# Optimization experiments

Hardware: AMD Instinct MI355X
Metric: run time of the kernel (lower is better)

## Reference

```python
"""One layer of a Griffin-style parallel hybrid decoder trunk (causal), plus final RMSNorm.

Inputs:
  x: (BATCH, SEQ, D_MODEL) residual stream
  p: (DEPTH, BATCH, SEQ, PLE_DIM) per-layer input embeddings
  parameters stacked over a leading DEPTH axis (final norm gain unstacked)
Output: (BATCH, SEQ, D_MODEL)

Per layer:
  h = RMSNorm(x)
  [u_x | u_g | q | k | v | g_lru | g_att] = h @ W_in          (one combined projection)
  recurrent branch: RG-LRU(causal depthwise conv4(u_x)) * gelu(u_g)
  attention branch: stick-breaking attention(q, k, v), strictly causal, no positions
  m = sigmoid(g_lru) * (y_lru @ W_br_lru) + sigmoid(g_att) * (y_att @ W_br_att)
  x = x + m @ W_out
  x = x + relu(RMSNorm(x) @ W_up)^2 @ W_down
  x = x + sigmoid(RMSNorm(x) @ W_pg) * (p[l] @ W_ple)
"""
import jax, jax.numpy as jnp
from jax import lax
import numpy as np

D_MODEL = 1024
BATCH = 2
SEQ = 8192
DEPTH = 1

LRU_WIDTH = D_MODEL
LRU_BLOCKS = 16
LRU_BLOCK_W = LRU_WIDTH // LRU_BLOCKS
LRU_C = 8.0
CONV_W = 4
ATT_HEADS = 16
ATT_HEAD_DIM = 64
ATT_WIDTH = ATT_HEADS * ATT_HEAD_DIM
Q_BLOCK = 128
D_FF = 4 * D_MODEL
PLE_DIM = 256
NORM_EPS = 1e-6

IN_SPLITS = [LRU_WIDTH, LRU_WIDTH, ATT_WIDTH, ATT_WIDTH, ATT_WIDTH, D_MODEL, D_MODEL]
IN_WIDTH = sum(IN_SPLITS)


def rmsnorm(x, g):
    x32 = x.astype(jnp.float32)
    y = x32 * lax.rsqrt(jnp.mean(x32 * x32, axis=-1, keepdims=True) + NORM_EPS)
    return (y * g.astype(jnp.float32)).astype(x.dtype)


def causal_depthwise_conv(x, w, b):
    S = x.shape[1]
    xp = jnp.pad(x, ((0, 0), (CONV_W - 1, 0), (0, 0)))
    y = b
    for k in range(CONV_W):
        y = y + w[k] * xp[:, k:k + S]
    return y


def rg_lru(x, w_r, b_r, w_i, b_i, lam):
    B, S, W = x.shape
    xb = x.reshape(B, S, LRU_BLOCKS, LRU_BLOCK_W)
    r = jax.nn.sigmoid((jnp.einsum('bsnc,ncd->bsnd', xb, w_r).reshape(B, S, W) + b_r).astype(jnp.float32))
    i = jax.nn.sigmoid((jnp.einsum('bsnc,ncd->bsnd', xb, w_i).reshape(B, S, W) + b_i).astype(jnp.float32))
    log_a = -LRU_C * r * jax.nn.softplus(-lam.astype(jnp.float32))
    a = jnp.exp(log_a)
    mult = jnp.sqrt(-jnp.expm1(2.0 * log_a))
    u = mult * (i * x.astype(jnp.float32))

    def combine(left, right):
        a_l, u_l = left
        a_r, u_r = right
        return a_l * a_r, a_r * u_l + u_r

    _, h = lax.associative_scan(combine, (a, u), axis=1)
    return h.astype(x.dtype)


def stick_breaking_attention(q, k, v):
    B, H, S, Dh = q.shape
    n_blk = S // Q_BLOCK
    scale = Dh ** -0.5
    q_blocks = q.reshape(B, H, n_blk, Q_BLOCK, Dh).transpose(2, 0, 1, 3, 4)
    key_pos = jnp.arange(S)

    def one_block(args):
        q_blk, blk = args
        z = jnp.einsum('bhqd,bhkd->bhqk', q_blk, k).astype(jnp.float32) * scale
        q_pos = blk * Q_BLOCK + jnp.arange(Q_BLOCK)
        causal = key_pos[None, :] < q_pos[:, None]
        log_1m = jnp.where(causal, jax.nn.log_sigmoid(-z), 0.0)
        suffix = lax.cumsum(log_1m, axis=3, reverse=True) - log_1m
        att = jnp.where(causal, jnp.exp(jax.nn.log_sigmoid(z) + suffix), 0.0)
        return jnp.einsum('bhqk,bhkd->bhqd', att.astype(v.dtype), v)

    out = lax.map(one_block, (q_blocks, jnp.arange(n_blk)))
    return out.transpose(1, 2, 0, 3, 4).reshape(B, H, S, Dh)


def setup_inputs(seed: int = 0) -> dict:
    key = jax.random.key(seed)
    ks = jax.random.split(key, 24)
    f32 = jnp.float32

    def nrm(k, shape, fan_in):
        return jax.random.normal(k, shape, f32) * (fan_in ** -0.5)

    def gain(k, shape):
        return 1.0 + 0.02 * jax.random.normal(k, shape, f32)

    u = jax.random.uniform(ks[10], (DEPTH, LRU_WIDTH), f32, 0.9, 0.999)
    a0 = u ** (1.0 / LRU_C)
    lam = jnp.log(a0) - jnp.log1p(-a0)
    return {
        'x': jax.random.normal(ks[0], (BATCH, SEQ, D_MODEL), f32),
        'p': jax.random.normal(ks[1], (DEPTH, BATCH, SEQ, PLE_DIM), f32),
        'norm_mix_g': gain(ks[2], (DEPTH, D_MODEL)),
        'w_in': nrm(ks[3], (DEPTH, D_MODEL, IN_WIDTH), D_MODEL),
        'conv_w': nrm(ks[4], (DEPTH, CONV_W, LRU_WIDTH), CONV_W),
        'conv_b': 0.02 * jax.random.normal(ks[5], (DEPTH, LRU_WIDTH), f32),
        'w_rgate': nrm(ks[6], (DEPTH, LRU_BLOCKS, LRU_BLOCK_W, LRU_BLOCK_W), LRU_BLOCK_W),
        'b_rgate': 0.02 * jax.random.normal(ks[7], (DEPTH, LRU_WIDTH), f32),
        'w_igate': nrm(ks[8], (DEPTH, LRU_BLOCKS, LRU_BLOCK_W, LRU_BLOCK_W), LRU_BLOCK_W),
        'b_igate': 0.02 * jax.random.normal(ks[9], (DEPTH, LRU_WIDTH), f32),
        'lru_lambda': lam,
        'w_br_lru': nrm(ks[11], (DEPTH, LRU_WIDTH, D_MODEL), LRU_WIDTH),
        'w_br_att': nrm(ks[12], (DEPTH, ATT_WIDTH, D_MODEL), ATT_WIDTH),
        'w_out': nrm(ks[13], (DEPTH, D_MODEL, D_MODEL), D_MODEL),
        'norm_mlp_g': gain(ks[14], (DEPTH, D_MODEL)),
        'w_mlp_up': nrm(ks[15], (DEPTH, D_MODEL, D_FF), D_MODEL),
        'w_mlp_down': nrm(ks[16], (DEPTH, D_FF, D_MODEL), D_FF),
        'norm_ple_g': gain(ks[17], (DEPTH, D_MODEL)),
        'w_ple_gate': nrm(ks[18], (DEPTH, D_MODEL, D_MODEL), D_MODEL),
        'w_ple': nrm(ks[19], (DEPTH, PLE_DIM, D_MODEL), PLE_DIM),
        'norm_final_g': gain(ks[20], (D_MODEL,)),
    }


def reference(x, p, norm_mix_g, w_in, conv_w, conv_b, w_rgate, b_rgate, w_igate, b_igate,
              lru_lambda, w_br_lru, w_br_att, w_out, norm_mlp_g, w_mlp_up, w_mlp_down,
              norm_ple_g, w_ple_gate, w_ple, norm_final_g):
    B, S, _ = x.shape
    split_idx = [int(s) for s in np.cumsum(IN_SPLITS)[:-1]]
    for l in range(DEPTH):
        h = rmsnorm(x, norm_mix_g[l])
        proj = h @ w_in[l]
        u_x, u_g, q, k, v, g_lru, g_att = jnp.split(proj, split_idx, axis=-1)

        c = causal_depthwise_conv(u_x, conv_w[l], conv_b[l])
        y_lru = rg_lru(c, w_rgate[l], b_rgate[l], w_igate[l], b_igate[l], lru_lambda[l]) * jax.nn.gelu(u_g)

        to_heads = lambda t: t.reshape(B, S, ATT_HEADS, ATT_HEAD_DIM).transpose(0, 2, 1, 3)
        y_att = stick_breaking_attention(to_heads(q), to_heads(k), to_heads(v))
        y_att = y_att.transpose(0, 2, 1, 3).reshape(B, S, ATT_WIDTH)

        merged = jax.nn.sigmoid(g_lru) * (y_lru @ w_br_lru[l]) + jax.nn.sigmoid(g_att) * (y_att @ w_br_att[l])
        x = x + merged @ w_out[l]

        h2 = rmsnorm(x, norm_mlp_g[l])
        x = x + jnp.square(jax.nn.relu(h2 @ w_mlp_up[l])) @ w_mlp_down[l]

        h3 = rmsnorm(x, norm_ple_g[l])
        x = x + jax.nn.sigmoid(h3 @ w_ple_gate[l]) * (p[l] @ w_ple[l])
    return rmsnorm(x, norm_final_g)
```

## Files before the change

### kernel.hip

```cpp
#include <hip/hip_runtime.h>
#include <hip/hip_cooperative_groups.h>
#include <cstdio>
#include <cstdint>
namespace cg = cooperative_groups;

#ifndef MK_PER_PHASE
#define MK_PER_PHASE 0
#endif

namespace pg8 {
#define PG8_LAS __attribute__((address_space(3)))
typedef unsigned short bf16_t;
typedef short bf16x8 __attribute__((ext_vector_type(8)));
typedef float f32x4 __attribute__((ext_vector_type(4)));
typedef unsigned u32x4 __attribute__((ext_vector_type(4)));
constexpr int BM = 256, BK = 64, HALF = 128, HTB = HALF * BK * 2  , STAGE_BYTES = 8 * HTB, NXCD = 8, WGM = 4;

__host__ __device__ __forceinline__ int lds_byte(int r, int c) { const int st = (r >> 4) * 2 + (c >> 5), rr = r & 15, cc = c & 31, ob = rr * 64 + cc * 2; return st * 1024 + (ob ^ (((ob >> 9) & 1) << 5)); }
__host__ __device__ __forceinline__ void stage_rc(int b, int& R, int& C) { const int st = b / 1024, sb = b % 1024, swz = sb ^ (((sb >> 9) & 1) << 5); R = (st >> 1) * 16 + swz / 64; C = (st & 1) * 32 + (swz % 64) / 2; }
__host__ __device__ __forceinline__ int perm32(int rho) { const int n = rho >> 4, i = rho & 15; return 8 * (i >> 2) + 4 * n + (i & 3); }

struct Unit { const char* A; const char* B; int pm, pn, kind; };

__device__ __forceinline__ void swz_tile(int wgid, int nM, int nN, int& pm, int& pn) {
    const int nwg = nM * nN;
    { const int q = nwg / NXCD, r = nwg % NXCD, xcd = wgid % NXCD, off = wgid / NXCD; wgid = (xcd < r ? xcd * (q + 1) : r * (q + 1) + (xcd - r) * q) + off; }
    const int nig = WGM * nN, gid = wgid / nig, fm = gid * WGM, gsz = (nM - fm) < WGM ? (nM - fm) : WGM;
    pm = fm + ((wgid % nig) % gsz); pn = (wgid % nig) / gsz;
}
struct Sched2 {
    const char *A0, *B0, *A1, *B1; int nM0, nN0, nM1, nN1, mode, G, c; size_t tstep;
    __device__ __forceinline__ bool next(int i, Unit& u) const {
        int pm, pn;
        if (mode == 0) {
            const int L = i * G + c, n0 = nM0 * nN0;
            if (L < n0) { swz_tile(L, nM0, nN0, pm, pn); u.pm = pm; u.pn = pn; u.kind = 0; u.A = A0 + (size_t)pm * tstep; u.B = B0 + (size_t)pn * tstep; return true; }
            const int L1 = L - n0; if (L1 >= nM1 * nN1) return false;
            swz_tile(L1, nM1, nN1, pm, pn); u.pm = pm; u.pn = pn; u.kind = 1; u.A = A1 + (size_t)pm * tstep; u.B = B1 + (size_t)pn * tstep; return true;
        } else {
            const int T = (i >> 1) * G + c; if (T >= nM0 * nN0) return false;
            swz_tile(T, nM0, nN0, pm, pn); u.pm = pm; u.pn = pn; u.kind = i & 1;
            u.A = ((i & 1) ? A1 : A0) + (size_t)pm * tstep; u.B = ((i & 1) ? B1 : B0) + (size_t)pn * tstep; return true;
        }
    }
};

template <class Epi, class Sched, bool ALIGN_EPI = false, bool SP2 = false>
__device__ __forceinline__ void gemm_phase(PG8_LAS unsigned char* lds, const int K, const Sched& S, const Epi& E) {
    int tid_ = threadIdx.x; asm volatile("" : "+v"(tid_));
    const int tid = tid_, wid = __builtin_amdgcn_readfirstlane(tid >> 6), lane = tid & 63, wr = wid >> 2, wc = wid & 3, fr = lane & 15, fq = lane >> 4;
    const int nt = K / BK;
    unsigned voffA[2], voffB[2];
#pragma unroll
    for (int i = 0; i < 2; ++i) { int R, C; stage_rc(tid * 16 + i * 8192, R, C); const int Rb = Epi::PERM ? ((R & ~31) + perm32(R & 31)) : R;
        voffA[i] = (unsigned)(R * K + C) * 2u; voffB[i] = (unsigned)(Rb * K + C) * 2u; }
    const size_t kstep = (size_t)(BK * 2);
    const size_t hstep = (size_t)HALF * K * 2;
    const unsigned ldsw = (unsigned)wid * 1024u;
    const int aoff = lds_byte(wr * 64 + fr, fq * 8), boff = lds_byte(wc * 32 + fr, fq * 8);
#define PG8_SA(b, h) (((b) * 2 + (h)) * HTB)
#define PG8_SB(b, h) ((4 + (b) * 2 + (h)) * HTB)
#define PG8_STAGE(bufoff, gbase, voff) do { _Pragma("unroll") for (int _i = 0; _i < 2; ++_i) \
        __builtin_amdgcn_global_load_lds((const unsigned*)((const char*)(gbase) + (voff)[_i]), (PG8_LAS unsigned*)(lds + (bufoff) + ldsw + _i * 8192), 16, 0, 0); } while (0)
#define PG8_LDA(dst, b, h) do { _Pragma("unroll") for (int m = 0; m < 4; ++m) _Pragma("unroll") for (int k = 0; k < 2; ++k) dst[m][k] = *(const PG8_LAS bf16x8*)(lds + PG8_SA(b, h) + aoff + m * 2048 + k * 1024); } while (0)
#define PG8_LDB(dst, b, h) do { _Pragma("unroll") for (int n = 0; n < 2; ++n) _Pragma("unroll") for (int k = 0; k < 2; ++k) dst[n][k] = *(const PG8_LAS bf16x8*)(lds + PG8_SB(b, h) + boff + n * 2048 + k * 1024); } while (0)
#define PG8_MMA(ai, bj, At, Bt) do { __builtin_amdgcn_s_setprio(1); _Pragma("unroll") for (int m = 0; m < 4; ++m) _Pragma("unroll") for (int n = 0; n < 2; ++n) _Pragma("unroll") for (int k = 0; k < 2; ++k) \
        acc[ai][bj][m][n] = __builtin_amdgcn_mfma_f32_16x16x32_bf16(Bt[n][k], At[m][k], acc[ai][bj][m][n], 0, 0, 0); __builtin_amdgcn_s_setprio(0); } while (0)
#define PG8_WAIT_V(n) asm volatile("s_waitcnt vmcnt(" #n ")" ::: "memory")
#define PG8_WAIT_L(n) asm volatile("s_waitcnt lgkmcnt(" #n ")" ::: "memory")
#define PG8_BAR __builtin_amdgcn_s_barrier()
#define PG8_SCHED __builtin_amdgcn_sched_barrier(0)
    Unit cur, nxt; int ui = 0;
    if (!S.next(0, cur)) return;
    f32x4 acc[2][2][4][2];
#pragma unroll
    for (int a = 0; a < 2; ++a)
#pragma unroll
        for (int b = 0; b < 2; ++b)
#pragma unroll
            for (int m = 0; m < 4; ++m)
#pragma unroll
                for (int n = 0; n < 2; ++n) acc[a][b][m][n] = (f32x4){0.f, 0.f, 0.f, 0.f};
    bf16x8 At[4][2], B0[2][2], B1[2][2];
    const char* cA = cur.A; const char* cB = cur.B;
    if constexpr (SP2) {
        PG8_STAGE(PG8_SB(0, 0), cB, voffB); PG8_STAGE(PG8_SB(0, 1), cB + hstep, voffB); PG8_STAGE(PG8_SA(0, 0), cA, voffA); PG8_STAGE(PG8_SA(0, 1), cA + hstep, voffA);
        if (wr == 1) PG8_BAR;
        PG8_WAIT_V(2); PG8_BAR;
        PG8_STAGE(PG8_SB(1, 0), cB + kstep, voffB); PG8_STAGE(PG8_SA(1, 0), cA + kstep, voffA); PG8_STAGE(PG8_SB(1, 1), cB + hstep + kstep, voffB);
        PG8_WAIT_V(6); PG8_BAR;
// ... 51 lines not shown
#pragma unroll
                for (int m = 0; m < 4; ++m)
#pragma unroll
                    for (int n = 0; n < 2; ++n) acc[a][b][m][n] = (f32x4){0.f, 0.f, 0.f, 0.f};
        }
        cur = nxt; cA = nA; cB = nB; ++ui;
        if constexpr (ALIGN_EPI) { if (wr == 1) PG8_BAR; }
    }
    PG8_WAIT_V(0);
    if constexpr (!ALIGN_EPI) { if (wr == 0) PG8_BAR; }
    PG8_BAR;
#undef PG8_SA
#undef PG8_SB
#undef PG8_STAGE
#undef PG8_LDA
#undef PG8_LDB
#undef PG8_MMA
#undef PG8_WAIT_V
#undef PG8_WAIT_L
#undef PG8_BAR
#undef PG8_SCHED
}}

constexpr int NB = 2, SEQ = 8192, DM = 1024, MT = NB * SEQ, NH = 16, HD = 64, FF = 4096, PLE = 256, NIN = 7168, NMAIN = 6144;
constexpr float EPS = 1e-6f, LOG2E = 1.4426950408889634f, LN2 = 0.6931471805599453f;
constexpr int NWAVES = 8, NPHASE = 10;
constexpr int LDS_BYTES = 151552;

constexpr size_t MiB = 1u << 20;
constexpr size_t WS_KMAX = 0, WS_AGG = 1 * MiB, WS_SS1 = 2 * MiB, WS_SS2 = 3 * MiB, WS_SS3 = 4 * MiB, WS_WGF = 5 * MiB, WS_BAR = 6 * MiB, BAR_BYTES = 16384;
constexpr size_t WS_WIN = 8 * MiB, WS_WBRL = 22 * MiB, WS_WBRA = 24 * MiB, WS_WOUT = 26 * MiB, WS_WUP = 28 * MiB, WS_WDN = 36 * MiB, WS_WPG = 44 * MiB, WS_WPLE = 46 * MiB;
constexpr size_t WS_PB = 48 * MiB;
constexpr size_t WS_XN = 56 * MiB;
constexpr size_t WS_UX = 88 * MiB;
constexpr size_t WS_UG = 120 * MiB;
constexpr size_t WS_Q = 152 * MiB;
constexpr size_t WS_K = 184 * MiB;
constexpr size_t WS_VT = 216 * MiB;
constexpr size_t WS_END = 248 * MiB;

#define LAS __attribute__((address_space(3)))
typedef unsigned short bf16_t;
typedef short bf16x8 __attribute__((ext_vector_type(8)));
typedef float f32x4 __attribute__((ext_vector_type(4)));
typedef float f32x16 __attribute__((ext_vector_type(16)));
typedef unsigned u32x4 __attribute__((ext_vector_type(4)));
typedef unsigned u32x2 __attribute__((ext_vector_type(2)));
typedef float f32x2_t __attribute__((ext_vector_type(2)));
typedef __bf16 bf16x2_t __attribute__((ext_vector_type(2)));

__device__ __forceinline__ unsigned cvt_pk(float lo, float hi) { f32x2_t v = {lo, hi}; bf16x2_t b = __builtin_convertvector(v, bf16x2_t); return __builtin_bit_cast(unsigned, b); }
__device__ __forceinline__ float bflo(unsigned w) { return __builtin_bit_cast(float, w << 16); }
__device__ __forceinline__ float bfhi(unsigned w) { return __builtin_bit_cast(float, w & 0xffff0000u); }
__device__ __forceinline__ float fsigmoid(float v) { return __builtin_amdgcn_rcpf(1.f + __builtin_amdgcn_exp2f(-LOG2E * v)); }
__device__ __forceinline__ float gelu_tanh(float v) { const float y = 1.5957691216057308f * (v + 0.044715f * v * v * v); return v * fsigmoid(y); }
// ... 102 lines not shown
        }
        const int sec = u.pn >> 2, cs = colt - sec * 1024;
        bf16_t* base = sec == 0 ? UX : sec == 1 ? UG : sec == 2 ? Q : sec == 3 ? K : sec == 4 ? GL : GA;
#pragma unroll
        for (int ai = 0; ai < 2; ++ai)
#pragma unroll
            for (int m = 0; m < 4; ++m) { bf16_t* rowp = base + (size_t)(row0 + ai * 128 + m * 16) * DM + cs;
#pragma unroll
                for (int bj = 0; bj < 2; ++bj) { f32x4 v0 = acc[ai][bj][m][0], v1 = acc[ai][bj][m][1];
                    if (sec == 1) {
#pragma unroll
                        for (int e = 0; e < 4; ++e) { v0[e] = gelu_tanh(v0[e]); v1[e] = gelu_tanh(v1[e]); }
                    } else if (sec == 2) { v0 = v0 * 0.125f; v1 = v1 * 0.125f; }
                    else if (sec >= 4) {
#pragma unroll
                        for (int e = 0; e < 4; ++e) { v0[e] = fsigmoid(v0[e]); v1[e] = fsigmoid(v1[e]); }
                    }
                    const u32x4 w = pack8(v0, v1);
                    *(u32x4*)(rowp + bj * 128) = w;
} }
    }
};

struct EpiBr {
    static constexpr bool PERM = true;
    bf16_t* MG; const bf16_t* GL; const bf16_t* GA;
    __device__ __forceinline__ bool keep(const pg8::Unit& u) const { return u.kind == 0; }
    __device__ __forceinline__ void operator()(f32x4 (&acc)[2][2][4][2], const pg8::Unit& u, int wr, int wc, int fr, int fq) const {
        const int row0 = u.pm * 256 + wr * 64 + fr, colt = u.pn * 256 + wc * 32 + 8 * fq;
#pragma unroll
        for (int ai = 0; ai < 2; ++ai) {
            u32x4 gav[4][2], glv[4][2];
#pragma unroll
            for (int m = 0; m < 4; ++m)
#pragma unroll
                for (int bj = 0; bj < 2; ++bj) { const size_t o = (size_t)(row0 + ai * 128 + m * 16) * DM + colt + bj * 128;
                    gav[m][bj] = *(const u32x4*)(GA + o); glv[m][bj] = u.kind == 0 ? *(const u32x4*)(GL + o) : gav[m][bj]; }
            __builtin_amdgcn_sched_barrier(0);
#pragma unroll
            for (int m = 0; m < 4; ++m)
#pragma unroll
                for (int bj = 0; bj < 2; ++bj) { const size_t o = (size_t)(row0 + ai * 128 + m * 16) * DM + colt + bj * 128;
                    const u32x4 ga = gav[m][bj];
                    float a8[8] = {bflo(ga.x), bfhi(ga.x), bflo(ga.y), bfhi(ga.y), bflo(ga.z), bfhi(ga.z), bflo(ga.w), bfhi(ga.w)};
#pragma unroll
                    for (int e = 0; e < 8; ++e) a8[e] = fmaxf(a8[e], 1e-30f);
                    if (u.kind == 0) { const u32x4 gl = glv[m][bj];
                        const float l8[8] = {bflo(gl.x), bfhi(gl.x), bflo(gl.y), bfhi(gl.y), bflo(gl.z), bfhi(gl.z), bflo(gl.w), bfhi(gl.w)};
#pragma unroll
                        for (int e = 0; e < 4; ++e) { acc[ai][bj][m][0][e] *= l8[e] * __builtin_amdgcn_rcpf(a8[e]); acc[ai][bj][m][1][e] *= l8[4 + e] * __builtin_amdgcn_rcpf(a8[4 + e]); }
                    } else { f32x4 v0 = acc[ai][bj][m][0], v1 = acc[ai][bj][m][1];
#pragma unroll
                        for (int e = 0; e < 4; ++e) { v0[e] *= a8[e]; v1[e] *= a8[4 + e]; }
                        *(u32x4*)(MG + o) = pack8(v0, v1); } }
            __builtin_amdgcn_sched_barrier(0); }
    }
};

template <bool IN_BF16>
struct EpiRes {
    static constexpr bool PERM = true;
    __device__ __forceinline__ bool keep(const pg8::Unit&) const { return false; }
    const void* xin; bf16_t* xb; float* ss;
    __device__ __forceinline__ void operator()(EPI_ARGS) const {
        const int row0 = u.pm * 256 + wr * 64 + fr, colt = u.pn * 256 + wc * 32 + 8 * fq;
#pragma unroll
        for (int ai = 0; ai < 2; ++ai) {
            f32x4 xa[4][2], xc[4][2]; u32x4 xt[4][2];
#pragma unroll
            for (int m = 0; m < 4; ++m)
#pragma unroll
                for (int bj = 0; bj < 2; ++bj) { const size_t o = (size_t)(row0 + ai * 128 + m * 16) * DM + colt + bj * 128;
                    if (IN_BF16) xt[m][bj] = *(const u32x4*)((const bf16_t*)xin + o);
                    else { xa[m][bj] = *(const f32x4*)((const float*)xin + o); xc[m][bj] = *(const f32x4*)((const float*)xin + o + 4); } }
            __builtin_amdgcn_sched_barrier(0);
#pragma unroll
            for (int m = 0; m < 4; ++m) { const int row = row0 + ai * 128 + m * 16; const size_t ro = (size_t)row * DM + colt; float s = 0.f;
#pragma unroll
                for (int bj = 0; bj < 2; ++bj) { const size_t o = ro + bj * 128;
                    f32x4 v0 = acc[ai][bj][m][0], v1 = acc[ai][bj][m][1];
                    if (IN_BF16) { const u32x4 t = xt[m][bj];
                        v0[0] += bflo(t.x); v0[1] += bfhi(t.x); v0[2] += bflo(t.y); v0[3] += bfhi(t.y); v1[0] += bflo(t.z); v1[1] += bfhi(t.z); v1[2] += bflo(t.w); v1[3] += bfhi(t.w);
                    } else { v0 = v0 + xa[m][bj]; v1 = v1 + xc[m][bj]; }
                    *(u32x4*)(xb + o) = pack8(v0, v1);
                    s += ((v0[0] * v0[0] + v0[1] * v0[1]) + (v0[2] * v0[2] + v0[3] * v0[3])) + ((v1[0] * v1[0] + v1[1] * v1[1]) + (v1[2] * v1[2] + v1[3] * v1[3])); }
                s += __shfl_xor(s, 16); s += __shfl_xor(s, 32);
                if (fq == 0) ss[(size_t)row * 16 + u.pn * 4 + wc] = s; }
            __builtin_amdgcn_sched_barrier(0); }
    }
};

struct EpiUp {
    static constexpr bool PERM = true;
    __device__ __forceinline__ bool keep(const pg8::Unit&) const { return false; }
    bf16_t* H; const float* ss;
    __device__ __forceinline__ void operator()(EPI_ARGS) const {
        const int row0 = u.pm * 256 + wr * 64 + fr, colt = u.pn * 256 + wc * 32 + 8 * fq;
#pragma unroll
        for (int ai = 0; ai < 2; ++ai) {
            float rsv[4];
#pragma unroll
            for (int m = 0; m < 4; ++m) rsv[m] = row_rstd(ss, row0 + ai * 128 + m * 16);
            __builtin_amdgcn_sched_barrier(0);
#pragma unroll
            for (int m = 0; m < 4; ++m) { const int row = row0 + ai * 128 + m * 16; const float rs = rsv[m]; bf16_t* rowp = H + (size_t)row * FF + colt;
#pragma unroll
                for (int bj = 0; bj < 2; ++bj) { f32x4 v0 = acc[ai][bj][m][0] * rs, v1 = acc[ai][bj][m][1] * rs;
#pragma unroll
                    for (int e = 0; e < 4; ++e) { const float a = fmaxf(v0[e], 0.f), b = fmaxf(v1[e], 0.f); v0[e] = a * a; v1[e] = b * b; }
                    *(u32x4*)(rowp + bj * 128) = pack8(v0, v1); } }
            __builtin_amdgcn_sched_barrier(0); }
    }
};

struct EpiE {
    static constexpr bool PERM = true;
    __device__ __forceinline__ bool keep(const pg8::Unit&) const { return false; }
    bf16_t* E;
    __device__ __forceinline__ void operator()(EPI_ARGS) const {
        const int row0 = u.pm * 256 + wr * 64 + fr, colt = u.pn * 256 + wc * 32 + 8 * fq;
#pragma unroll
        for (int ai = 0; ai < 2; ++ai)
#pragma unroll
            for (int m = 0; m < 4; ++m) { bf16_t* rowp = E + (size_t)(row0 + ai * 128 + m * 16) * DM + colt;
#pragma unroll
                for (int bj = 0; bj < 2; ++bj) *(u32x4*)(rowp + bj * 128) = pack8(acc[ai][bj][m][0], acc[ai][bj][m][1]); }
    }
};

struct EpiPle {
    static constexpr bool PERM = true;
    __device__ __forceinline__ bool keep(const pg8::Unit&) const { return false; }
    const bf16_t* x2; bf16_t* E; const float* ss_in; float* ss_out;
    __device__ __forceinline__ void operator()(EPI_ARGS) const {
        const int row0 = u.pm * 256 + wr * 64 + fr, colt = u.pn * 256 + wc * 32 + 8 * fq;
#pragma unroll
        for (int ai = 0; ai < 2; ++ai)
#pragma unroll
        for (int mh = 0; mh < 2; ++mh) {
            float rsv[2]; u32x4 evv[2][2], xvv[2][2];
#pragma unroll
            for (int mm = 0; mm < 2; ++mm) { const int m = 2 * mh + mm; rsv[mm] = row_rstd(ss_in, row0 + ai * 128 + m * 16);
#pragma unroll
                for (int bj = 0; bj < 2; ++bj) { const size_t o = (size_t)(row0 + ai * 128 + m * 16) * DM + colt + bj * 128; evv[mm][bj] = *(const u32x4*)(E + o); xvv[mm][bj] = *(const u32x4*)(x2 + o); } }
            __builtin_amdgcn_sched_barrier(0);
#pragma unroll
            for (int mm = 0; mm < 2; ++mm) { const int m = 2 * mh + mm; const int row = row0 + ai * 128 + m * 16; const float rs = rsv[mm]; const size_t ro = (size_t)row * DM + colt; float s = 0.f;
#pragma unroll
                for (int bj = 0; bj < 2; ++bj) { const size_t o = ro + bj * 128;
                    const u32x4 ev = evv[mm][bj], xv = xvv[mm][bj];
                    f32x4 g0 = acc[ai][bj][m][0] * rs, g1 = acc[ai][bj][m][1] * rs;
#pragma unroll
                    for (int e = 0; e < 4; ++e) { g0[e] = fsigmoid(g0[e]); g1[e] = fsigmoid(g1[e]); }
                    f32x4 v0, v1;
                    v0[0] = bflo(xv.x) + g0[0] * bflo(ev.x); v0[1] = bfhi(xv.x) + g0[1] * bfhi(ev.x); v0[2] = bflo(xv.y) + g0[2] * bflo(ev.y); v0[3] = bfhi(xv.y) + g0[3] * bfhi(ev.y);
                    v1[0] = bflo(xv.z) + g1[0] * bflo(ev.z); v1[1] = bfhi(xv.z) + g1[1] * bfhi(ev.z); v1[2] = bflo(xv.w) + g1[2] * bflo(ev.w); v1[3] = bfhi(xv.w) + g1[3] * bfhi(ev.w);
                    *(u32x4*)(E + o) = pack8(v0, v1);
                    s += ((v0[0] * v0[0] + v0[1] * v0[1]) + (v0[2] * v0[2] + v0[3] * v0[3])) + ((v1[0] * v1[0] + v1[1] * v1[1]) + (v1[2] * v1[2] + v1[3] * v1[3])); }
                s += __shfl_xor(s, 16); s += __shfl_xor(s, 32);
                if (fq == 0) ss_out[(size_t)row * 16 + u.pn * 4 + wc] = s; }
            __builtin_amdgcn_sched_barrier(0); }
    }
};

__device__ __forceinline__ void p0_transpose_item(const float* W, int K, int N, bf16_t* WT, int k0, int n0, int drow0, const float* gs, LAS float* scr, int lane) {
    float wv[32];
#pragma unroll
    for (int i = 0; i < 32; ++i) wv[i] = W[(size_t)(k0 + 2 * i + (lane >> 5)) * N + n0 + (lane & 31)];
    if (gs) {
#pragma unroll
        for (int i = 0; i < 32; ++i) wv[i] *= gs[k0 + 2 * i + (lane >> 5)]; }
#pragma unroll
    for (int i = 0; i < 32; ++i) scr[(2 * i + (lane >> 5)) * 33 + (lane & 31)] = wv[i];
    asm volatile("s_waitcnt lgkmcnt(0)" ::: "memory");
    const int c = lane & 7;
#pragma unroll
    for (int j = 0; j < 4; ++j) { const int n = (lane >> 3) + 8 * j; const LAS float* s = scr + (8 * c) * 33 + n;
        u32x4 o; o.x = cvt_pk(s[0 * 33], s[1 * 33]); o.y = cvt_pk(s[2 * 33], s[3 * 33]); o.z = cvt_pk(s[4 * 33], s[5 * 33]); o.w = cvt_pk(s[6 * 33], s[7 * 33]);
        *(u32x4*)(WT + (size_t)(drow0 + n) * K + k0 + 8 * c) = o; }
    asm volatile("s_waitcnt lgkmcnt(0)" ::: "memory");
}

struct Ptrs {
    const float *x, *p, *g_mix, *w_in, *conv_w, *conv_b, *w_rg, *b_rg, *w_ig, *b_ig, *lam, *w_brl, *w_bra, *w_out, *g_mlp, *w_up, *w_dn, *g_ple, *w_pg, *w_ple, *g_fin;
    float* out; unsigned char* ws;
};

template <int PART>
__device__ __forceinline__ void phase0(const Ptrs& P, LAS float* scr, int gw, int NGW, int lane) {
    unsigned char* ws = P.ws;
    constexpr int I_IN = (DM / 64) * (NIN / 32), I_SQ = (DM / 64) * (DM / 32), I_UP = (DM / 64) * (FF / 32), I_DN = (FF / 64) * (DM / 32), I_PLE = (PLE / 64) * (DM / 32);
    constexpr int NITEMS = PART == 0 ? I_IN : 4 * I_SQ + I_UP + I_DN + I_PLE;
    for (int it = gw; it < NITEMS; it += NGW) {
        int r = PART == 0 ? it : it + I_IN;
        if (r < I_IN) { const int nblk = NIN / 32, kb = r / nblk, nb = r % nblk, n0 = 32 * nb, sec = n0 >> 10;
            const int d0 = sec < 4 ? n0 : (sec == 4 ? NMAIN + (n0 - 4096) : n0 - 1024);
            p0_transpose_item(P.w_in, DM, NIN, (bf16_t*)(ws + WS_WIN), 64 * kb, n0, d0 - n0 + n0, nullptr, scr, lane); continue; } r -= I_IN;
        if (r < I_SQ) { const int nblk = DM / 32; p0_transpose_item(P.w_brl, DM, DM, (bf16_t*)(ws + WS_WBRL), 64 * (r / nblk), 32 * (r % nblk), 32 * (r % nblk), nullptr, scr, lane); continue; } r -= I_SQ;
        if (r < I_SQ) { const int nblk = DM / 32; p0_transpose_item(P.w_bra, DM, DM, (bf16_t*)(ws + WS_WBRA), 64 * (r / nblk), 32 * (r % nblk), 32 * (r % nblk), nullptr, scr, lane); continue; } r -= I_SQ;
        if (r < I_SQ) { const int nblk = DM / 32; p0_transpose_item(P.w_out, DM, DM, (bf16_t*)(ws + WS_WOUT), 64 * (r / nblk), 32 * (r % nblk), 32 * (r % nblk), nullptr, scr, lane); continue; } r -= I_SQ;
        if (r < I_SQ) { const int nblk = DM / 32; p0_transpose_item(P.w_pg, DM, DM, (bf16_t*)(ws + WS_WPG), 64 * (r / nblk), 32 * (r % nblk), 32 * (r % nblk), P.g_ple, scr, lane); continue; } r -= I_SQ;
        if (r < I_UP) { const int nblk = FF / 32; p0_transpose_item(P.w_up, DM, FF, (bf16_t*)(ws + WS_WUP), 64 * (r / nblk), 32 * (r % nblk), 32 * (r % nblk), P.g_mlp, scr, lane); continue; } r -= I_UP;
        if (r < I_DN) { const int nblk = DM / 32; p0_transpose_item(P.w_dn, FF, DM, (bf16_t*)(ws + WS_WDN), 64 * (r / nblk), 32 * (r % nblk), 32 * (r % nblk), nullptr, scr, lane); continue; } r -= I_DN;
        { const int nblk = DM / 32; p0_transpose_item(P.w_ple, PLE, DM, (bf16_t*)(ws + WS_WPLE), 64 * (r / nblk), 32 * (r % nblk), 32 * (r % nblk), nullptr, scr, lane); }
    }
    bf16_t* XN = (bf16_t*)(ws + WS_XN);
    if (PART == 0)
    for (int m = gw; m < MT; m += NGW) {
        const f32x4* xr = (const f32x4*)(P.x + (size_t)m * DM) + lane; const f32x4* gr = (const f32x4*)P.g_mix + lane;
        f32x4 v[4]; float s = 0.f;
#pragma unroll
        for (int j = 0; j < 4; ++j) { v[j] = xr[64 * j]; s += (v[j][0] * v[j][0] + v[j][1] * v[j][1]) + (v[j][2] * v[j][2] + v[j][3] * v[j][3]); }
        const float rstd = __builtin_amdgcn_rsqf(wave_sum(s) * (1.f / DM) + EPS);
        u32x2* o8 = (u32x2*)(XN + (size_t)m * DM) + lane;
#pragma unroll
        for (int j = 0; j < 4; ++j) { const f32x4 g = gr[64 * j]; u32x2 o; o.x = cvt_pk(v[j][0] * rstd * g[0], v[j][1] * rstd * g[1]); o.y = cvt_pk(v[j][2] * rstd * g[2], v[j][3] * rstd * g[3]); o8[64 * j] = o; }
    }
    if (PART == 1) { bf16_t* PB = (bf16_t*)(ws + WS_PB); const int ngrp = MT * PLE / 8;
#pragma unroll 4
        for (int gidx = gw * 64 + lane; gidx < ngrp; gidx += NGW * 64) { const f32x4 a = *(const f32x4*)(P.p + (size_t)gidx * 8), b = *(const f32x4*)(P.p + (size_t)gidx * 8 + 4); *(u32x4*)(PB + (size_t)gidx * 8) = pack8(a, b); } }
    if (PART == 0) { bf16_t* WGF = (bf16_t*)(ws + WS_WGF);
        for (int f = gw; f < 256; f += NGW) { const int kk = f & 3, cbh = (f >> 2) & 1, gate = (f >> 3) & 1, n = f >> 4;
            const float* w = (gate ? P.w_ig : P.w_rg) + (size_t)n * 4096 + (size_t)(16 * kk + 8 * (lane >> 5)) * 64 + 32 * cbh + (lane & 31);
            u32x4 o; o.x = cvt_pk(w[0], w[64]); o.y = cvt_pk(w[128], w[192]); o.z = cvt_pk(w[256], w[320]); o.w = cvt_pk(w[384], w[448]);
            *(u32x4*)(WGF + ((size_t)f * 64 + lane) * 8) = o; } }
}

template <bool PASS_B>
__device__ __forceinline__ void lru_unit(const Ptrs& P, LAS unsigned char* wlds  , int wu, int lane) {
    unsigned char* ws = P.ws;
    const bf16_t* UX = (const bf16_t*)(ws + WS_UX); bf16_t* UG = (bf16_t*)(ws + WS_UG); bf16_t* YL = (bf16_t*)(ws + WS_XN);
    float* AGG = (float*)(ws + WS_AGG); const bf16_t* WGF = (const bf16_t*)(ws + WS_WGF);
    const int n = wu & 15, chunk = (wu >> 4) & 63, b = wu >> 10, r32 = lane & 31, hh = lane >> 5;
    const size_t tokbase = (size_t)b * SEQ;
    float st[2], atot[2], cbr[2], cbi[2], csp[2];
#pragma unroll
    for (int cbh = 0; cbh < 2; ++cbh) { const int ch = 64 * n + 32 * cbh + r32;
        cbr[cbh] = P.b_rg[ch]; cbi[cbh] = P.b_ig[ch];
        const float l = P.lam[ch]; csp[cbh] = 8.f * LOG2E * (fmaxf(-l, 0.f) + log1pf(expf(-fabsf(l))));
// ... 226 lines not shown
    const int lo = args.ph_lo, hi = args.ph_hi;
#ifndef REPMASK
#define REPMASK 0
#endif
#define NREP(k) (((REPMASK >> (k)) & 1) ? 2 : 1)
#ifndef PHMASK
#define PHMASK 0x3ff
#endif
#define IN(k) (((PHMASK >> (k)) & 1) && lo <= (k) && (k) < hi)
    volatile LAS unsigned* MISC = (volatile LAS unsigned*)(lds + 147456);
    if (threadIdx.x < 64) MISC[threadIdx.x] = 0u;
    __syncthreads();
    XcdBarrier bar = xcd_barrier_post((unsigned*)(ws + WS_BAR), MISC + 8);
    if (args.ph_hi > 1000) grid.sync();
#define SEAM(k) do { if (IN(k) && IN((k) + 1)) { xcd_barrier(bar); } } while (0)
    bf16_t* GL = (bf16_t*)P.out; bf16_t* GA = GL + (size_t)MT * DM;

    for (int rep_ = 0; rep_ < NREP(0); ++rep_) { if (rep_) xcd_barrier(bar);
    if (IN(0)) { PHASE_IDS phase0<0>(P, (LAS float*)(lds + wave * 18432), gw, NGW, lane); __syncthreads(); }
    }
    SEAM(0);
    for (int rep_ = 0; rep_ < NREP(1); ++rep_) { if (rep_) xcd_barrier(bar);
    if (IN(1)) {
        pg8::Sched2 S; S.A0 = (const char*)(ws + WS_XN); S.B0 = (const char*)(ws + WS_WIN); S.nM0 = MT / 256; S.nN0 = NMAIN / 256;
        S.A1 = (const char*)(ws + WS_WIN) + (size_t)NMAIN * DM * 2; S.B1 = (const char*)(ws + WS_XN); S.nM1 = DM / 256; S.nN1 = MT / 256; S.mode = 0; S.G = G; S.c = bx; S.tstep = (size_t)256 * DM * 2;
        EpiIn E{(bf16_t*)(ws + WS_UX), (bf16_t*)(ws + WS_UG), (bf16_t*)(ws + WS_Q), (bf16_t*)(ws + WS_K), GL, GA, (bf16_t*)(ws + WS_VT)};
        pg8::gemm_phase<EpiIn, pg8::Sched2, true, true>(lds, DM, S, E);
    }
    }
    SEAM(1);
    {
    if (IN(2)) { PHASE_IDS
        const bool conv_first = (wave & 4) != 0;
#pragma unroll 1
        for (int step = 0; step < 2; ++step) {
            int l2 = lane; asm volatile("" : "+v"(l2));
            if ((step == 0) == conv_first) phase0<1>(P, (LAS float*)(lds + wave * 18432), gw, NGW, l2);
            else { for (int wu = gw; wu < NB * 64 * 16; wu += NGW) lru_unit<true>(P, lds + wave * 18432, wu, l2); } } }
    }
    SEAM(2);
    if (IN(3)) {
        PHASE_IDS
        const bool attn_first = (wave & 4) != 0;
#pragma unroll 1
        for (int step = 0; step < 2; ++step) {
            if ((step == 0) == attn_first) {
                if ((REPMASK >> 10) & 1) { for (int wu = gw; wu < NB * NH * (SEQ / 32); wu += NGW) attn_unit<true>(P, lds + wave * 18432, wu, lane); }
                for (int wu = gw; wu < NB * NH * (SEQ / 32); wu += NGW) attn_unit<false>(P, lds + wave * 18432, wu, lane);
            } else {
                for (int wu = gw; wu < NB * 64 * 16; wu += NGW) lru_light(P, wu, lane);
// ... 88 lines not shown
```

Before: 884.4 us.

## Compute gate projections in FP8 MFMA as a separate GEMM pass

Splits the two sigmoid-gate column blocks (g_lru, g_att) out of the main input projection into a separate GEMM. That GEMM runs on FP8 MFMA, using an FP8 copy of the normalized activations written during RMSNorm and FP8-transposed weights pre-scaled by 32. The aim is to cut MFMA and load cost for a third of the input projection. Several epilogues also drop their explicit load-prefetch staging and sched barriers in favour of inline loads. This trades precision on the gate values and adds an extra pass with its own pipeline fill and drain.

```diff
diff --git a/kernel.hip b/kernel.hip
--- a/kernel.hip
+++ b/kernel.hip
@@ -45,7 +45,7 @@
     }
 };
 
-template <class Epi, class Sched, bool ALIGN_EPI = false, bool SP2 = false>
+template <class Epi, class Sched, bool ALIGN_EPI = false, bool SP2 = false, bool FP8 = false>
 __device__ __forceinline__ void gemm_phase(PG8_LAS unsigned char* lds, const int K, const Sched& S, const Epi& E) {
     int tid_ = threadIdx.x; asm volatile("" : "+v"(tid_));
     const int tid = tid_, wid = __builtin_amdgcn_readfirstlane(tid >> 6), lane = tid & 63, wr = wid >> 2, wc = wid & 3, fr = lane & 15, fq = lane >> 4;
@@ -64,8 +64,10 @@
         __builtin_amdgcn_global_load_lds((const unsigned*)((const char*)(gbase) + (voff)[_i]), (PG8_LAS unsigned*)(lds + (bufoff) + ldsw + _i * 8192), 16, 0, 0); } while (0)
 #define PG8_LDA(dst, b, h) do { _Pragma("unroll") for (int m = 0; m < 4; ++m) _Pragma("unroll") for (int k = 0; k < 2; ++k) dst[m][k] = *(const PG8_LAS bf16x8*)(lds + PG8_SA(b, h) + aoff + m * 2048 + k * 1024); } while (0)
 #define PG8_LDB(dst, b, h) do { _Pragma("unroll") for (int n = 0; n < 2; ++n) _Pragma("unroll") for (int k = 0; k < 2; ++k) dst[n][k] = *(const PG8_LAS bf16x8*)(lds + PG8_SB(b, h) + boff + n * 2048 + k * 1024); } while (0)
-#define PG8_MMA(ai, bj, At, Bt) do { __builtin_amdgcn_s_setprio(1); _Pragma("unroll") for (int m = 0; m < 4; ++m) _Pragma("unroll") for (int n = 0; n < 2; ++n) _Pragma("unroll") for (int k = 0; k < 2; ++k) \
-        acc[ai][bj][m][n] = __builtin_amdgcn_mfma_f32_16x16x32_bf16(Bt[n][k], At[m][k], acc[ai][bj][m][n], 0, 0, 0); __builtin_amdgcn_s_setprio(0); } while (0)
+#define PG8_MMA(ai, bj, At, Bt) do { __builtin_amdgcn_s_setprio(1); _Pragma("unroll") for (int m = 0; m < 4; ++m) _Pragma("unroll") for (int n = 0; n < 2; ++n) _Pragma("unroll") for (int k = 0; k < 2; ++k) { \
+        if constexpr (FP8) { typedef long i64x2_t __attribute__((ext_vector_type(2))); const i64x2_t a2_ = __builtin_bit_cast(i64x2_t, At[m][k]), b2_ = __builtin_bit_cast(i64x2_t, Bt[n][k]); \
+            acc[ai][bj][m][n] = __builtin_amdgcn_mfma_f32_16x16x32_fp8_fp8(b2_[0], a2_[0], acc[ai][bj][m][n], 0, 0, 0); acc[ai][bj][m][n] = __builtin_amdgcn_mfma_f32_16x16x32_fp8_fp8(b2_[1], a2_[1], acc[ai][bj][m][n], 0, 0, 0); } \
+        else acc[ai][bj][m][n] = __builtin_amdgcn_mfma_f32_16x16x32_bf16(Bt[n][k], At[m][k], acc[ai][bj][m][n], 0, 0, 0); } __builtin_amdgcn_s_setprio(0); } while (0)
 #define PG8_WAIT_V(n) asm volatile("s_waitcnt vmcnt(" #n ")" ::: "memory")
 #define PG8_WAIT_L(n) asm volatile("s_waitcnt lgkmcnt(" #n ")" ::: "memory")
 #define PG8_BAR __builtin_amdgcn_s_barrier()
@@ -163,7 +165,7 @@
 #undef PG8_SCHED
 }}
 
-constexpr int NB = 2, SEQ = 8192, DM = 1024, MT = NB * SEQ, NH = 16, HD = 64, FF = 4096, PLE = 256, NIN = 7168, NMAIN = 6144;
+constexpr int NB = 2, SEQ = 8192, DM = 1024, MT = NB * SEQ, NH = 16, HD = 64, FF = 4096, PLE = 256, NIN = 7168, NMAIN = 4096, NGATE = 2048;
 constexpr float EPS = 1e-6f, LOG2E = 1.4426950408889634f, LN2 = 0.6931471805599453f;
 constexpr int NWAVES = 8, NPHASE = 10;
 constexpr int LDS_BYTES = 151552;
@@ -172,6 +174,7 @@
 constexpr size_t WS_KMAX = 0, WS_AGG = 1 * MiB, WS_SS1 = 2 * MiB, WS_SS2 = 3 * MiB, WS_SS3 = 4 * MiB, WS_WGF = 5 * MiB, WS_BAR = 6 * MiB, BAR_BYTES = 16384;
 constexpr size_t WS_WIN = 8 * MiB, WS_WBRL = 22 * MiB, WS_WBRA = 24 * MiB, WS_WOUT = 26 * MiB, WS_WUP = 28 * MiB, WS_WDN = 36 * MiB, WS_WPG = 44 * MiB, WS_WPLE = 46 * MiB;
 constexpr size_t WS_PB = 48 * MiB;
+constexpr size_t WS_XN8 = 24 * MiB, WS_WG8 = 40 * MiB;
 constexpr size_t WS_XN = 56 * MiB;
 constexpr size_t WS_UX = 88 * MiB;
 constexpr size_t WS_UG = 120 * MiB;
@@ -320,6 +323,25 @@
     }
 };
 
+struct EpiGate {
+    static constexpr bool PERM = true;
+    __device__ __forceinline__ bool keep(const pg8::Unit&) const { return false; }
+    bf16_t *GL, *GA;
+    __device__ __forceinline__ void operator()(EPI_ARGS) const {
+        const int row0 = u.pm * 256 + wr * 64 + fr, colt = u.pn * 256 + wc * 32 + 8 * fq, sec = u.pn >> 2, cs = colt - sec * 1024;
+        bf16_t* base = sec ? GA : GL;
+#pragma unroll
+        for (int ai = 0; ai < 2; ++ai)
+#pragma unroll
+            for (int m = 0; m < 4; ++m) { bf16_t* rowp = base + (size_t)(row0 + ai * 128 + m * 16) * DM + cs;
+#pragma unroll
+                for (int bj = 0; bj < 2; ++bj) { f32x4 v0 = acc[ai][bj][m][0] * 0.03125f, v1 = acc[ai][bj][m][1] * 0.03125f;
+#pragma unroll
+                    for (int e = 0; e < 4; ++e) { v0[e] = fsigmoid(v0[e]); v1[e] = fsigmoid(v1[e]); }
+                    *(u32x4*)(rowp + bj * 128) = pack8(v0, v1); } }
+    }
+};
+
 struct EpiBr {
     static constexpr bool PERM = true;
     bf16_t* MG; const bf16_t* GL; const bf16_t* GA;
@@ -327,31 +349,23 @@
     __device__ __forceinline__ void operator()(f32x4 (&acc)[2][2][4][2], const pg8::Unit& u, int wr, int wc, int fr, int fq) const {
         const int row0 = u.pm * 256 + wr * 64 + fr, colt = u.pn * 256 + wc * 32 + 8 * fq;
 #pragma unroll
-        for (int ai = 0; ai < 2; ++ai) {
-            u32x4 gav[4][2], glv[4][2];
-#pragma unroll
-            for (int m = 0; m < 4; ++m)
-#pragma unroll
-                for (int bj = 0; bj < 2; ++bj) { const size_t o = (size_t)(row0 + ai * 128 + m * 16) * DM + colt + bj * 128;
-                    gav[m][bj] = *(const u32x4*)(GA + o); glv[m][bj] = u.kind == 0 ? *(const u32x4*)(GL + o) : gav[m][bj]; }
-            __builtin_amdgcn_sched_barrier(0);
-#pragma unroll
-            for (int m = 0; m < 4; ++m)
-#pragma unroll
-                for (int bj = 0; bj < 2; ++bj) { const size_t o = (size_t)(row0 + ai * 128 + m * 16) * DM + colt + bj * 128;
-                    const u32x4 ga = gav[m][bj];
+        for (int ai = 0; ai < 2; ++ai)
+#pragma unroll
+            for (int m = 0; m < 4; ++m) { const size_t ro = (size_t)(row0 + ai * 128 + m * 16) * DM + colt;
+#pragma unroll
+                for (int bj = 0; bj < 2; ++bj) { const size_t o = ro + bj * 128;
+                    const u32x4 ga = *(const u32x4*)(GA + o);
                     float a8[8] = {bflo(ga.x), bfhi(ga.x), bflo(ga.y), bfhi(ga.y), bflo(ga.z), bfhi(ga.z), bflo(ga.w), bfhi(ga.w)};
 #pragma unroll
                     for (int e = 0; e < 8; ++e) a8[e] = fmaxf(a8[e], 1e-30f);
-                    if (u.kind == 0) { const u32x4 gl = glv[m][bj];
+                    if (u.kind == 0) { const u32x4 gl = *(const u32x4*)(GL + o);
                         const float l8[8] = {bflo(gl.x), bfhi(gl.x), bflo(gl.y), bfhi(gl.y), bflo(gl.z), bfhi(gl.z), bflo(gl.w), bfhi(gl.w)};
 #pragma unroll
                         for (int e = 0; e < 4; ++e) { acc[ai][bj][m][0][e] *= l8[e] * __builtin_amdgcn_rcpf(a8[e]); acc[ai][bj][m][1][e] *= l8[4 + e] * __builtin_amdgcn_rcpf(a8[4 + e]); }
                     } else { f32x4 v0 = acc[ai][bj][m][0], v1 = acc[ai][bj][m][1];
 #pragma unroll
                         for (int e = 0; e < 4; ++e) { v0[e] *= a8[e]; v1[e] *= a8[4 + e]; }
-                        *(u32x4*)(MG + o) = pack8(v0, v1); } }
-            __builtin_amdgcn_sched_barrier(0); }
+                        *(u32x4*)(MG + o) = pack8(v0, v1); } } }
     }
 };
 
@@ -363,28 +377,19 @@
     __device__ __forceinline__ void operator()(EPI_ARGS) const {
         const int row0 = u.pm * 256 + wr * 64 + fr, colt = u.pn * 256 + wc * 32 + 8 * fq;
 #pragma unroll
-        for (int ai = 0; ai < 2; ++ai) {
-            f32x4 xa[4][2], xc[4][2]; u32x4 xt[4][2];
-#pragma unroll
-            for (int m = 0; m < 4; ++m)
-#pragma unroll
-                for (int bj = 0; bj < 2; ++bj) { const size_t o = (size_t)(row0 + ai * 128 + m * 16) * DM + colt + bj * 128;
-                    if (IN_BF16) xt[m][bj] = *(const u32x4*)((const bf16_t*)xin + o);
-                    else { xa[m][bj] = *(const f32x4*)((const float*)xin + o); xc[m][bj] = *(const f32x4*)((const float*)xin + o + 4); } }
-            __builtin_amdgcn_sched_barrier(0);
+        for (int ai = 0; ai < 2; ++ai)
 #pragma unroll
             for (int m = 0; m < 4; ++m) { const int row = row0 + ai * 128 + m * 16; const size_t ro = (size_t)row * DM + colt; float s = 0.f;
 #pragma unroll
                 for (int bj = 0; bj < 2; ++bj) { const size_t o = ro + bj * 128;
                     f32x4 v0 = acc[ai][bj][m][0], v1 = acc[ai][bj][m][1];
-                    if (IN_BF16) { const u32x4 t = xt[m][bj];
+                    if (IN_BF16) { const u32x4 t = *(const u32x4*)((const bf16_t*)xin + o);
                         v0[0] += bflo(t.x); v0[1] += bfhi(t.x); v0[2] += bflo(t.y); v0[3] += bfhi(t.y); v1[0] += bflo(t.z); v1[1] += bfhi(t.z); v1[2] += bflo(t.w); v1[3] += bfhi(t.w);
-                    } else { v0 = v0 + xa[m][bj]; v1 = v1 + xc[m][bj]; }
+                    } else { v0 = v0 + *(const f32x4*)((const float*)xin + o); v1 = v1 + *(const f32x4*)((const float*)xin + o + 4); }
                     *(u32x4*)(xb + o) = pack8(v0, v1);
                     s += ((v0[0] * v0[0] + v0[1] * v0[1]) + (v0[2] * v0[2] + v0[3] * v0[3])) + ((v1[0] * v1[0] + v1[1] * v1[1]) + (v1[2] * v1[2] + v1[3] * v1[3])); }
                 s += __shfl_xor(s, 16); s += __shfl_xor(s, 32);
                 if (fq == 0) ss[(size_t)row * 16 + u.pn * 4 + wc] = s; }
-            __builtin_amdgcn_sched_barrier(0); }
     }
 };
 
@@ -395,19 +400,14 @@
     __device__ __forceinline__ void operator()(EPI_ARGS) const {
         const int row0 = u.pm * 256 + wr * 64 + fr, colt = u.pn * 256 + wc * 32 + 8 * fq;
 #pragma unroll
-        for (int ai = 0; ai < 2; ++ai) {
-            float rsv[4];
-#pragma unroll
-            for (int m = 0; m < 4; ++m) rsv[m] = row_rstd(ss, row0 + ai * 128 + m * 16);
-            __builtin_amdgcn_sched_barrier(0);
-#pragma unroll
-            for (int m = 0; m < 4; ++m) { const int row = row0 + ai * 128 + m * 16; const float rs = rsv[m]; bf16_t* rowp = H + (size_t)row * FF + colt;
+        for (int ai = 0; ai < 2; ++ai)
+#pragma unroll
+            for (int m = 0; m < 4; ++m) { const int row = row0 + ai * 128 + m * 16; const float rs = row_rstd(ss, row); bf16_t* rowp = H + (size_t)row * FF + colt;
 #pragma unroll
                 for (int bj = 0; bj < 2; ++bj) { f32x4 v0 = acc[ai][bj][m][0] * rs, v1 = acc[ai][bj][m][1] * rs;
 #pragma unroll
                     for (int e = 0; e < 4; ++e) { const float a = fmaxf(v0[e], 0.f), b = fmaxf(v1[e], 0.f); v0[e] = a * a; v1[e] = b * b; }
                     *(u32x4*)(rowp + bj * 128) = pack8(v0, v1); } }
-            __builtin_amdgcn_sched_barrier(0); }
     }
 };
 
@@ -435,18 +435,10 @@
 #pragma unroll
         for (int ai = 0; ai < 2; ++ai)
 #pragma unroll
-        for (int mh = 0; mh < 2; ++mh) {
-            float rsv[2]; u32x4 evv[2][2], xvv[2][2];
-#pragma unroll
-            for (int mm = 0; mm < 2; ++mm) { const int m = 2 * mh + mm; rsv[mm] = row_rstd(ss_in, row0 + ai * 128 + m * 16);
-#pragma unroll
-                for (int bj = 0; bj < 2; ++bj) { const size_t o = (size_t)(row0 + ai * 128 + m * 16) * DM + colt + bj * 128; evv[mm][bj] = *(const u32x4*)(E + o); xvv[mm][bj] = *(const u32x4*)(x2 + o); } }
-            __builtin_amdgcn_sched_barrier(0);
-#pragma unroll
-            for (int mm = 0; mm < 2; ++mm) { const int m = 2 * mh + mm; const int row = row0 + ai * 128 + m * 16; const float rs = rsv[mm]; const size_t ro = (size_t)row * DM + colt; float s = 0.f;
+            for (int m = 0; m < 4; ++m) { const int row = row0 + ai * 128 + m * 16; const float rs = row_rstd(ss_in, row); const size_t ro = (size_t)row * DM + colt; float s = 0.f;
 #pragma unroll
                 for (int bj = 0; bj < 2; ++bj) { const size_t o = ro + bj * 128;
-                    const u32x4 ev = evv[mm][bj], xv = xvv[mm][bj];
+                    const u32x4 ev = *(const u32x4*)(E + o), xv = *(const u32x4*)(x2 + o);
                     f32x4 g0 = acc[ai][bj][m][0] * rs, g1 = acc[ai][bj][m][1] * rs;
 #pragma unroll
                     for (int e = 0; e < 4; ++e) { g0[e] = fsigmoid(g0[e]); g1[e] = fsigmoid(g1[e]); }
@@ -456,11 +448,12 @@
                     *(u32x4*)(E + o) = pack8(v0, v1);
                     s += ((v0[0] * v0[0] + v0[1] * v0[1]) + (v0[2] * v0[2] + v0[3] * v0[3])) + ((v1[0] * v1[0] + v1[1] * v1[1]) + (v1[2] * v1[2] + v1[3] * v1[3])); }
                 s += __shfl_xor(s, 16); s += __shfl_xor(s, 32);
-                if (fq == 0) ss_out[(size_t)row * 16 + u.pn * 4 + wc] = s; }
-            __builtin_amdgcn_sched_barrier(0); }
+                if (fq == 0) ss_out[(size_t)row * 16 + u.pn * 4 + wc] = s; __builtin_amdgcn_sched_barrier(0); }
     }
 };
 
+__device__ __forceinline__ unsigned pk_fp8x4(float a, float b, float c, float d) { int w = 0; w = __builtin_amdgcn_cvt_pk_fp8_f32(a, b, w, false); w = __builtin_amdgcn_cvt_pk_fp8_f32(c, d, w, true); return (unsigned)w; }
+template <bool F8 = false>
 __device__ __forceinline__ void p0_transpose_item(const float* W, int K, int N, bf16_t* WT, int k0, int n0, int drow0, const float* gs, LAS float* scr, int lane) {
     float wv[32];
 #pragma unroll
@@ -474,8 +467,10 @@
     const int c = lane & 7;
 #pragma unroll
     for (int j = 0; j < 4; ++j) { const int n = (lane >> 3) + 8 * j; const LAS float* s = scr + (8 * c) * 33 + n;
-        u32x4 o; o.x = cvt_pk(s[0 * 33], s[1 * 33]); o.y = cvt_pk(s[2 * 33], s[3 * 33]); o.z = cvt_pk(s[4 * 33], s[5 * 33]); o.w = cvt_pk(s[6 * 33], s[7 * 33]);
-        *(u32x4*)(WT + (size_t)(drow0 + n) * K + k0 + 8 * c) = o; }
+        if (F8) { u32x2 o8; o8.x = pk_fp8x4(32.f * s[0 * 33], 32.f * s[1 * 33], 32.f * s[2 * 33], 32.f * s[3 * 33]); o8.y = pk_fp8x4(32.f * s[4 * 33], 32.f * s[5 * 33], 32.f * s[6 * 33], 32.f * s[7 * 33]);
+            *(u32x2*)((unsigned char*)WT + (size_t)(drow0 + n) * K + k0 + 8 * c) = o8; }
+        else { u32x4 o; o.x = cvt_pk(s[0 * 33], s[1 * 33]); o.y = cvt_pk(s[2 * 33], s[3 * 33]); o.z = cvt_pk(s[4 * 33], s[5 * 33]); o.w = cvt_pk(s[6 * 33], s[7 * 33]);
+            *(u32x4*)(WT + (size_t)(drow0 + n) * K + k0 + 8 * c) = o; } }
     asm volatile("s_waitcnt lgkmcnt(0)" ::: "memory");
 }
 
@@ -492,8 +487,9 @@
     for (int it = gw; it < NITEMS; it += NGW) {
         int r = PART == 0 ? it : it + I_IN;
         if (r < I_IN) { const int nblk = NIN / 32, kb = r / nblk, nb = r % nblk, n0 = 32 * nb, sec = n0 >> 10;
-            const int d0 = sec < 4 ? n0 : (sec == 4 ? NMAIN + (n0 - 4096) : n0 - 1024);
-            p0_transpose_item(P.w_in, DM, NIN, (bf16_t*)(ws + WS_WIN), 64 * kb, n0, d0 - n0 + n0, nullptr, scr, lane); continue; } r -= I_IN;
+            if (sec < 5) p0_transpose_item(P.w_in, DM, NIN, (bf16_t*)(ws + WS_WIN), 64 * kb, n0, n0, nullptr, scr, lane);
+            else p0_transpose_item<true>(P.w_in, DM, NIN, (bf16_t*)(ws + WS_WG8), 64 * kb, n0, n0 - 5120, nullptr, scr, lane);
+            continue; } r -= I_IN;
         if (r < I_SQ) { const int nblk = DM / 32; p0_transpose_item(P.w_brl, DM, DM, (bf16_t*)(ws + WS_WBRL), 64 * (r / nblk), 32 * (r % nblk), 32 * (r % nblk), nullptr, scr, lane); continue; } r -= I_SQ;
         if (r < I_SQ) { const int nblk = DM / 32; p0_transpose_item(P.w_bra, DM, DM, (bf16_t*)(ws + WS_WBRA), 64 * (r / nblk), 32 * (r % nblk), 32 * (r % nblk), nullptr, scr, lane); continue; } r -= I_SQ;
         if (r < I_SQ) { const int nblk = DM / 32; p0_transpose_item(P.w_out, DM, DM, (bf16_t*)(ws + WS_WOUT), 64 * (r / nblk), 32 * (r % nblk), 32 * (r % nblk), nullptr, scr, lane); continue; } r -= I_SQ;
@@ -510,9 +506,10 @@
 #pragma unroll
         for (int j = 0; j < 4; ++j) { v[j] = xr[64 * j]; s += (v[j][0] * v[j][0] + v[j][1] * v[j][1]) + (v[j][2] * v[j][2] + v[j][3] * v[j][3]); }
         const float rstd = __builtin_amdgcn_rsqf(wave_sum(s) * (1.f / DM) + EPS);
-        u32x2* o8 = (u32x2*)(XN + (size_t)m * DM) + lane;
-#pragma unroll
-        for (int j = 0; j < 4; ++j) { const f32x4 g = gr[64 * j]; u32x2 o; o.x = cvt_pk(v[j][0] * rstd * g[0], v[j][1] * rstd * g[1]); o.y = cvt_pk(v[j][2] * rstd * g[2], v[j][3] * rstd * g[3]); o8[64 * j] = o; }
+        u32x2* o8 = (u32x2*)(XN + (size_t)m * DM) + lane; unsigned* q8 = (unsigned*)(ws + WS_XN8 + (size_t)m * DM) + lane;
+#pragma unroll
+        for (int j = 0; j < 4; ++j) { const f32x4 g = gr[64 * j]; const float h0 = v[j][0] * rstd * g[0], h1 = v[j][1] * rstd * g[1], h2 = v[j][2] * rstd * g[2], h3 = v[j][3] * rstd * g[3];
+            u32x2 o; o.x = cvt_pk(h0, h1); o.y = cvt_pk(h2, h3); o8[64 * j] = o; q8[64 * j] = pk_fp8x4(h0, h1, h2, h3); }
     }
     if (PART == 1) { bf16_t* PB = (bf16_t*)(ws + WS_PB); const int ngrp = MT * PLE / 8;
 #pragma unroll 4
@@ -785,10 +782,14 @@
     SEAM(0);
     for (int rep_ = 0; rep_ < NREP(1); ++rep_) { if (rep_) xcd_barrier(bar);
     if (IN(1)) {
-        pg8::Sched2 S; S.A0 = (const char*)(ws + WS_XN); S.B0 = (const char*)(ws + WS_WIN); S.nM0 = MT / 256; S.nN0 = NMAIN / 256;
+        { pg8::Sched2 S; S.A0 = (const char*)(ws + WS_XN); S.B0 = (const char*)(ws + WS_WIN); S.nM0 = MT / 256; S.nN0 = NMAIN / 256;
         S.A1 = (const char*)(ws + WS_WIN) + (size_t)NMAIN * DM * 2; S.B1 = (const char*)(ws + WS_XN); S.nM1 = DM / 256; S.nN1 = MT / 256; S.mode = 0; S.G = G; S.c = bx; S.tstep = (size_t)256 * DM * 2;
         EpiIn E{(bf16_t*)(ws + WS_UX), (bf16_t*)(ws + WS_UG), (bf16_t*)(ws + WS_Q), (bf16_t*)(ws + WS_K), GL, GA, (bf16_t*)(ws + WS_VT)};
-        pg8::gemm_phase<EpiIn, pg8::Sched2, true, true>(lds, DM, S, E);
+        pg8::gemm_phase<EpiIn, pg8::Sched2, true, true>(lds, DM, S, E); }
+        __syncthreads();
+        { pg8::Sched2 S; S.A0 = (const char*)(ws + WS_XN8); S.B0 = (const char*)(ws + WS_WG8); S.nM0 = MT / 256; S.nN0 = NGATE / 256; S.A1 = S.A0; S.B1 = S.B0; S.nM1 = 0; S.nN1 = 0; S.mode = 0; S.G = G; S.c = bx; S.tstep = (size_t)256 * DM;
+        EpiGate E{GL, GA};
+        pg8::gemm_phase<EpiGate, pg8::Sched2, true, true, true>(lds, DM / 2, S, E); }
     }
     }
     SEAM(1);
```

New measurement: 874.1 us. Within noise of the previous version (-1.2%).
